# Performance work log

Measured on AMD Instinct MI355X. Metric: run time of the kernel, lower is better.

## Reference

```python
"""Hybrid bidirectional encoder trunk: DEPTH post-norm (DeepNorm) layers.

Each layer:
  h = x @ w_in                        single combined projection (B,S,2304), columns
                                      split among three parallel head groups:
    A  2-D neighbourhood attention on the (ROWS x GRID_W) token grid, 4 heads,
       8x16 clamped window, learned per-head 2-D relative-position bias
    B  sliding-window grouped-query attention (+-128 tokens), 8 q / 2 kv heads,
       learned per-head sink logit, shared T5 relative-position bias
    C  differential attention, 4 heads (q1,q2,k1,k2 of width 32, v of width 64),
       learned lambda, per-head RMS sub-norm, shared T5 relative-position bias
  m = concat(A, B, C) @ w_out         (B,S,1024)
  x = LayerNorm(alpha * x + m)
  x = LayerNorm(alpha * x + relu(x @ w_ff1)^2 @ w_ff2)
An input LayerNorm precedes the first layer so every sub-layer reads a normalised stream.
Input x: (BATCH, SEQ, D_MODEL) float32. Output: (BATCH, SEQ, D_MODEL).
"""
import math
import jax, jax.numpy as jnp
from jax import lax
import numpy as np

D_MODEL = 1024
BATCH = 4
SEQ = 8192
DEPTH = 2

GRID_W = 64
HEAD_DIM = 64
NA_HEADS = 4
NA_WIN_ROWS = 8
NA_WIN_COLS = 16
SW_HEADS = 8
SW_KV_HEADS = 2
SW_WINDOW = 128
SW_BLOCK = 128
DIFF_HEADS = 4
DIFF_QK_DIM = HEAD_DIM // 2
DIFF_V_DIM = HEAD_DIM
DIFF_BLOCK = 128
D_FF = 4 * D_MODEL
N_BUCKETS = 32
MAX_DISTANCE = 128
LN_EPS = 1e-5
NEG = -1e30

A_W = NA_HEADS * HEAD_DIM
B_Q_W = SW_HEADS * HEAD_DIM
B_KV_W = SW_KV_HEADS * HEAD_DIM
C_QK_W = DIFF_HEADS * 2 * DIFF_QK_DIM
C_V_W = DIFF_HEADS * DIFF_V_DIM
IN_SPLITS = (A_W, A_W, A_W, B_Q_W, B_KV_W, B_KV_W, C_QK_W, C_QK_W, C_V_W)
IS_VALUE = (0, 0, 1, 0, 0, 1, 0, 0, 1)
IN_WIDTH = A_W * 3 + B_Q_W + 2 * B_KV_W + 2 * C_QK_W + C_V_W
MIX_WIDTH = A_W + B_Q_W + C_V_W


def layer_norm(x, g, b):
    xf = x.astype(jnp.float32)
    mu = jnp.mean(xf, axis=-1, keepdims=True)
    xc = xf - mu
    var = jnp.mean(xc * xc, axis=-1, keepdims=True)
    y = xc * lax.rsqrt(var + LN_EPS) * g.astype(jnp.float32) + b.astype(jnp.float32)
    return y.astype(x.dtype)


def t5_bucket(rel):
    """Bidirectional T5 bucket of relative offset rel = key_pos - query_pos."""
    nb = N_BUCKETS // 2
    max_exact = nb // 2
    n = jnp.abs(rel)
    nf = jnp.maximum(n, 1).astype(jnp.float32)
    large = max_exact + (jnp.log(nf / max_exact) / math.log(MAX_DISTANCE / max_exact)
                         * (nb - max_exact)).astype(jnp.int32)
    large = jnp.minimum(large, nb - 1)
    return jnp.where(rel > 0, nb, 0) + jnp.where(n < max_exact, n, large)


def neighbourhood_attention(q, k, v, rpb):
    """q,k,v: (B,S,H,D); rpb: (H, 2*NA_WIN_ROWS-1, 2*NA_WIN_COLS-1)."""
    b, s, h, d = q.shape
    rows = s // GRID_W
    wr = min(NA_WIN_ROWS, rows)
    qg = q.reshape(b, rows, GRID_W, h, d)
    kg = k.reshape(b, rows, GRID_W, h, d)
    vg = v.reshape(b, rows, GRID_W, h, d)
    r = jnp.arange(rows)
    row_start = jnp.clip(r - wr // 2, 0, rows - wr)
    row_idx = row_start[:, None] + jnp.arange(wr)[None, :]
    k_rows = kg[:, row_idx]
    v_rows = vg[:, row_idx]
    c = jnp.arange(GRID_W)
    col_start = jnp.clip(c - NA_WIN_COLS // 2, 0, GRID_W - NA_WIN_COLS)
    col_off = c[None, :] - col_start[:, None]
    col_mask = (col_off >= 0) & (col_off < NA_WIN_COLS)
    dr = row_idx - r[:, None]
    dc = jnp.clip(c[None, :] - c[:, None], -(NA_WIN_COLS - 1), NA_WIN_COLS - 1)
    bias = rpb[:, dr + NA_WIN_ROWS - 1][..., dc + NA_WIN_COLS - 1]
    bias = bias.transpose(0, 1, 3, 2, 4).astype(jnp.float32)
    scores = jnp.einsum('brqhd,brwkhd->bhrqwk', qg, k_rows).astype(jnp.float32) * (d ** -0.5)
    scores = jnp.where(col_mask[:, None, :], scores + bias[None], NEG)
    sh = scores.shape
    p = jax.nn.softmax(scores.reshape(sh[:-2] + (sh[-2] * sh[-1],)), axis=-1).reshape(sh)
    out = jnp.einsum('bhrqwk,brwkhd->brqhd', p.astype(v.dtype), v_rows)
    return out.reshape(b, s, h, d)


def sliding_window_gqa(q, k, v, sink, bias_table):
    """q: (B,S,Hq,D); k,v: (B,S,Hkv,D); sink: (Hq,); bias_table: (N_BUCKETS, Hq)."""
    b, s, hq, d = q.shape
    hkv = k.shape[2]
    g = hq // hkv
    nblk = s // SW_BLOCK
    pad = ((0, 0), (SW_BLOCK, SW_BLOCK), (0, 0), (0, 0))
    kp = jnp.pad(k, pad).reshape(b, nblk + 2, SW_BLOCK, hkv, d)
    vp = jnp.pad(v, pad).reshape(b, nblk + 2, SW_BLOCK, hkv, d)
    k_band = jnp.concatenate([kp[:, :-2], kp[:, 1:-1], kp[:, 2:]], axis=2)
    v_band = jnp.concatenate([vp[:, :-2], vp[:, 1:-1], vp[:, 2:]], axis=2)
    qb = q.reshape(b, nblk, SW_BLOCK, hkv, g, d)
    scores = jnp.einsum('bnqhgd,bnkhd->bnhgqk', qb, k_band).astype(jnp.float32) * (d ** -0.5)
    qi = jnp.arange(SW_BLOCK)
    kj = jnp.arange(3 * SW_BLOCK) - SW_BLOCK
    rel = kj[None, :] - qi[:, None]
    bias = bias_table[t5_bucket(rel)].astype(jnp.float32)
    bias = bias.transpose(2, 0, 1).reshape(hkv, g, SW_BLOCK, 3 * SW_BLOCK)
    kpos = jnp.arange(nblk)[:, None] * SW_BLOCK + kj[None, :]
    valid = ((jnp.abs(rel) <= SW_WINDOW)[None]
             & ((kpos >= 0) & (kpos < s))[:, None, :])
    scores = jnp.where(valid[None, :, None, None], scores + bias, NEG)
    sink_col = jnp.broadcast_to(sink.astype(jnp.float32).reshape(hkv, g, 1, 1),
                                scores.shape[:-1] + (1,))
    p = jax.nn.softmax(jnp.concatenate([scores, sink_col], axis=-1), axis=-1)[..., :-1]
    out = jnp.einsum('bnhgqk,bnkhd->bnqhgd', p.astype(v.dtype), v_band)
    return out.reshape(b, s, hq, d)


def differential_attention(q, k, v, lam_q, lam_k, subln_g, bias_table, lam_init):
    """q,k: (B,S,H,2,Dqk); v: (B,S,H,Dv); lam_q,lam_k: (2,Dqk); subln_g: (Dv,);
    bias_table: (N_BUCKETS, H)."""
    b, s, h, _, dqk = q.shape
    nblk = s // DIFF_BLOCK
    scale = dqk ** -0.5
    lqf = lam_q.astype(jnp.float32)
    lkf = lam_k.astype(jnp.float32)
    lam = (jnp.exp(jnp.sum(lqf[0] * lkf[0])) - jnp.exp(jnp.sum(lqf[1] * lkf[1]))
           + lam_init)
    kpos = jnp.arange(s)
    qb = jnp.moveaxis(q.reshape(b, nblk, DIFF_BLOCK, h, 2, dqk), 1, 0)

    def block(args):
        q_blk, i = args
        qpos = i * DIFF_BLOCK + jnp.arange(DIFF_BLOCK)
        rel = kpos[None, :] - qpos[:, None]
        bias = jnp.moveaxis(bias_table[t5_bucket(rel)], -1, 0).astype(jnp.float32)
        scores = jnp.einsum('bqhmd,bkhmd->bhmqk', q_blk, k).astype(jnp.float32) * scale
        p = jax.nn.softmax(scores + bias[None, :, None], axis=-1)
        attn = p[:, :, 0] - lam * p[:, :, 1]
        return jnp.einsum('bhqk,bkhd->bqhd', attn.astype(v.dtype), v)

    out = lax.map(block, (qb, jnp.arange(nblk)))
    out = jnp.moveaxis(out, 0, 1).reshape(b, s, h, v.shape[-1])
    of = out.astype(jnp.float32)
    of = of * lax.rsqrt(jnp.mean(of * of, axis=-1, keepdims=True) + LN_EPS)
    of = of * subln_g.astype(jnp.float32) * (1.0 - lam_init)
    return of.astype(v.dtype)


def setup_inputs(seed: int = 0) -> dict:
    key = jax.random.key(seed)
    ks = jax.random.split(key, 20)
    beta = (8 * DEPTH) ** -0.25
    nrm = jax.random.normal
    col_scale = jnp.concatenate([
        jnp.full((w,), beta if isv else 1.0, jnp.float32) for w, isv in zip(IN_SPLITS, IS_VALUE)])
    x = nrm(ks[0], (BATCH, SEQ, D_MODEL), jnp.float32)
    ln_in_g = 1.0 + 0.02 * nrm(ks[1], (D_MODEL,), jnp.float32)
    ln_in_b = 0.02 * nrm(ks[2], (D_MODEL,), jnp.float32)
    t5_table = 0.2 * nrm(ks[3], (N_BUCKETS, SW_HEADS + DIFF_HEADS), jnp.float32)
    w_in = nrm(ks[4], (DEPTH, D_MODEL, IN_WIDTH), jnp.float32) * (D_MODEL ** -0.5) * col_scale
    w_out = nrm(ks[5], (DEPTH, MIX_WIDTH, D_MODEL), jnp.float32) * (MIX_WIDTH ** -0.5) * beta
    na_rpb = 0.2 * nrm(ks[6], (DEPTH, NA_HEADS, 2 * NA_WIN_ROWS - 1, 2 * NA_WIN_COLS - 1), jnp.float32)
    sw_sink = 0.5 * nrm(ks[7], (DEPTH, SW_HEADS), jnp.float32)
    diff_lam_q = 0.1 * nrm(ks[8], (DEPTH, 2, DIFF_QK_DIM), jnp.float32)
    diff_lam_k = 0.1 * nrm(ks[9], (DEPTH, 2, DIFF_QK_DIM), jnp.float32)
    diff_subln_g = 1.0 + 0.02 * nrm(ks[10], (DEPTH, DIFF_V_DIM), jnp.float32)
    ln_mix_g = 1.0 + 0.02 * nrm(ks[11], (DEPTH, D_MODEL), jnp.float32)
    ln_mix_b = 0.02 * nrm(ks[12], (DEPTH, D_MODEL), jnp.float32)
    w_ff1 = nrm(ks[13], (DEPTH, D_MODEL, D_FF), jnp.float32) * (D_MODEL ** -0.5)
    w_ff2 = nrm(ks[14], (DEPTH, D_FF, D_MODEL), jnp.float32) * (D_FF ** -0.5) * beta
    ln_ff_g = 1.0 + 0.02 * nrm(ks[15], (DEPTH, D_MODEL), jnp.float32)
    ln_ff_b = 0.02 * nrm(ks[16], (DEPTH, D_MODEL), jnp.float32)
    return {"x": x, "ln_in_g": ln_in_g, "ln_in_b": ln_in_b, "t5_table": t5_table,
            "w_in": w_in, "w_out": w_out, "na_rpb": na_rpb, "sw_sink": sw_sink,
            "diff_lam_q": diff_lam_q, "diff_lam_k": diff_lam_k, "diff_subln_g": diff_subln_g,
            "ln_mix_g": ln_mix_g, "ln_mix_b": ln_mix_b, "w_ff1": w_ff1, "w_ff2": w_ff2,
            "ln_ff_g": ln_ff_g, "ln_ff_b": ln_ff_b}


def reference(x, ln_in_g, ln_in_b, t5_table, w_in, w_out, na_rpb, sw_sink,
              diff_lam_q, diff_lam_k, diff_subln_g, ln_mix_g, ln_mix_b,
              w_ff1, w_ff2, ln_ff_g, ln_ff_b):
    alpha = (2 * DEPTH) ** 0.25
    b, s, _ = x.shape
    split_points = np.cumsum(IN_SPLITS)[:-1].tolist()
    sw_table = t5_table[:, :SW_HEADS]
    diff_table = t5_table[:, SW_HEADS:]
    x = layer_norm(x, ln_in_g, ln_in_b)
    for l in range(DEPTH):
        lam_init = 0.8 - 0.6 * math.exp(-0.3 * l)
        proj = x @ w_in[l]
        qa, ka, va, qb, kb, vb, qc, kc, vc = jnp.split(proj, split_points, axis=-1)
        oa = neighbourhood_attention(
            qa.reshape(b, s, NA_HEADS, HEAD_DIM), ka.reshape(b, s, NA_HEADS, HEAD_DIM),
            va.reshape(b, s, NA_HEADS, HEAD_DIM), na_rpb[l])
        ob = sliding_window_gqa(
            qb.reshape(b, s, SW_HEADS, HEAD_DIM), kb.reshape(b, s, SW_KV_HEADS, HEAD_DIM),
            vb.reshape(b, s, SW_KV_HEADS, HEAD_DIM), sw_sink[l], sw_table)
        oc = differential_attention(
            qc.reshape(b, s, DIFF_HEADS, 2, DIFF_QK_DIM), kc.reshape(b, s, DIFF_HEADS, 2, DIFF_QK_DIM),
            vc.reshape(b, s, DIFF_HEADS, DIFF_V_DIM), diff_lam_q[l], diff_lam_k[l],
            diff_subln_g[l], diff_table, lam_init)
        mix = jnp.concatenate([oa.reshape(b, s, A_W), ob.reshape(b, s, B_Q_W),
                               oc.reshape(b, s, C_V_W)], axis=-1) @ w_out[l]
        x = layer_norm(alpha * x + mix, ln_mix_g[l], ln_mix_b[l])
        hdn = jax.nn.relu(x @ w_ff1[l])
        x = layer_norm(alpha * x + (hdn * hdn) @ w_ff2[l], ln_ff_g[l], ln_ff_b[l])
    return x
```

## Files before the change

kernel.hip:

```cpp
#include <hip/hip_runtime.h>
#include <hip/hip_cooperative_groups.h>
#include <cstdio>
#include <cstdint>
namespace cg = cooperative_groups;
namespace pg8 {
#define PG8_LAS __attribute__((address_space(3)))
typedef unsigned short bf16_t;
typedef short bf16x8 __attribute__((ext_vector_type(8)));
typedef float f32x4 __attribute__((ext_vector_type(4)));
typedef unsigned u32x4 __attribute__((ext_vector_type(4)));
constexpr int BM = 256, BK = 64, HALF = 128, HTB = HALF * BK * 2  , STAGE_BYTES = 8 * HTB, NXCD = 8, WGM = 8;

__host__ __device__ __forceinline__ int lds_byte(int r, int c) { const int st = (r >> 4) * 2 + (c >> 5), rr = r & 15, cc = c & 31, ob = rr * 64 + cc * 2; return st * 1024 + (ob ^ (((ob >> 9) & 1) << 5)); }
__host__ __device__ __forceinline__ void stage_rc(int b, int& R, int& C) { const int st = b / 1024, sb = b % 1024, swz = sb ^ (((sb >> 9) & 1) << 5); R = (st >> 1) * 16 + swz / 64; C = (st & 1) * 32 + (swz % 64) / 2; }
__host__ __device__ __forceinline__ int perm32(int rho) { const int n = rho >> 4, i = rho & 15; return 8 * (i >> 2) + 4 * n + (i & 3); }

struct Unit { int pm, pn; };
struct Gemm { const bf16_t* A; const bf16_t* Bt; int M, N, K; };

struct StaticOrder {
    int nM, nN, nwg, G, c;
    __host__ __device__ void init(int M, int N, int G_, int c_) { nM = M / BM; nN = N / BM; nwg = nM * nN; G = G_; c = c_; }
    __host__ __device__ bool next(int i, Unit& u) const {
        const long L = (long)i * G + c; if (L >= nwg) return false;
// ... 186 lines not shown
constexpr size_t WS_X = 48 * MiB;
constexpr size_t WS_XN = 176 * MiB;
constexpr size_t WS_H = 240 * MiB;
constexpr size_t WS_PROJ = 240 * MiB;
constexpr size_t WS_MIX = 384 * MiB;
constexpr size_t WS_END = 496 * MiB;

namespace att {
typedef short bf16x8 __attribute__((ext_vector_type(8)));
typedef short s16x4 __attribute__((ext_vector_type(4)));
typedef float f32x16 __attribute__((ext_vector_type(16)));
typedef unsigned u32x2 __attribute__((ext_vector_type(2)));
constexpr int PITCH = NPROJ;
constexpr int SLOTB = 16384, NSLOT = 3;
constexpr int L_RING = 0, L_SCR = 49152, L_LUTB = 81920, L_LUTC = 94208, L_RPB = 98560, L_PAR = 106240, L_END = 106752;
constexpr int LUTB_W = 383, LUTC_W = 257;
constexpr float NEGBIG = -1e30f;
constexpr int THR = 6;
__device__ __forceinline__ int crow(int r, int hi) { return (r & 3) + 8 * (r >> 2) + 4 * hi; }
__device__ __forceinline__ void glds16(const void* gsrc, unsigned lds_dst) { unsigned keep;
    asm volatile("s_mov_b32 %0, m0\n\ts_mov_b32 m0, %2\n\ts_nop 0\n\tglobal_load_lds_dwordx4 %1, off\n\ts_mov_b32 m0, %0" : "=&s"(keep) : "v"(gsrc), "s"(lds_dst) : "memory"); }
typedef float f32x2_t __attribute__((ext_vector_type(2))); typedef __bf16 bf16x2_t __attribute__((ext_vector_type(2)));
__device__ __forceinline__ unsigned cvtpk(float lo, float hi) { f32x2_t v = {lo, hi}; bf16x2_t b = __builtin_convertvector(v, bf16x2_t); return __builtin_bit_cast(unsigned, b); }
typedef short v4i16_t __attribute__((ext_vector_type(4)));
__device__ __forceinline__ s16x4 vtr(const LAS char* p) { return __builtin_bit_cast(s16x4, __builtin_amdgcn_ds_read_tr16_b64_v4i16((LAS v4i16_t*)p)); }
__device__ __forceinline__ float swapmax(float m) { auto rr = __builtin_amdgcn_permlane32_swap(__float_as_uint(m), __float_as_uint(m), false, false); return fmaxf(__uint_as_float(rr[0]), __uint_as_float(rr[1])); }
__device__ __forceinline__ float swapsum(float m) { auto rr = __builtin_amdgcn_permlane32_swap(__float_as_uint(m), __float_as_uint(m), false, false); return __uint_as_float(rr[0]) + __uint_as_float(rr[1]); }
__device__ __forceinline__ int t5_bucket(int rel) {
    const int n = rel < 0 ? -rel : rel;
    const int b = n < 8 ? n : n < 12 ? 8 : n < 16 ? 9 : n < 23 ? 10 : n < 32 ? 11 : n < 46 ? 12 : n < 64 ? 13 : n < 91 ? 14 : 15;
    return b + (rel > 0 ? 16 : 0);
}
__device__ __forceinline__ void build_tables(LAS char* lds, const float* t5, const float* rpb, const float* sink, const float* lq, const float* lk, const float* g, int layer) {
    const int tid = threadIdx.x;
    LAS float* lutB = (LAS float*)(lds + L_LUTB); LAS float* lutC = (LAS float*)(lds + L_LUTC); LAS float* rp = (LAS float*)(lds + L_RPB); LAS float* par = (LAS float*)(lds + L_PAR);
    for (int i = tid; i < 8 * LUTB_W; i += 512) { const int h = i / LUTB_W, rel = i % LUTB_W - 191; const int a = rel < 0 ? -rel : rel;
        lutB[i] = a <= 128 ? t5[t5_bucket(rel) * 12 + h] * LOG2E : NEGBIG; }
    for (int i = tid; i < 4 * LUTC_W; i += 512) { const int h = i / LUTC_W, rel = i % LUTC_W - 128; lutC[i] = t5[t5_bucket(rel) * 12 + 8 + h] * LOG2E; }
    for (int i = tid; i < 4 * 15 * 31; i += 512) rp[i] = rpb[i] * LOG2E;
    if (tid < 64) {
        const int l = tid; float p0 = 0.f, p1 = 0.f;
        if (l < 32) { p0 = lq[l] * lk[l]; p1 = lq[32 + l] * lk[32 + l]; }
#pragma unroll
        for (int o = 1; o < 64; o <<= 1) { p0 += __shfl_xor(p0, o); p1 += __shfl_xor(p1, o); }
        const float lam_init = layer == 0 ? 0.2f : 0.35550906759097f;
        if (l == 0) { par[0] = expf(p0) - expf(p1) + lam_init; par[1] = 1.f - lam_init; }
        if (l < 8) par[8 + l] = sink[l] * LOG2E;
        par[16 + l] = g[l];
    }
    LDS_WAIT(); __syncthreads();
}

template <int MODE> __device__ __forceinline__ void attn_unit(LAS char* lds, const bf16* PROJ, bf16* MIX, int b, int hh, int blk) {
    int tid_ = threadIdx.x; asm volatile("" : "+v"(tid_));
    const int tid = tid_, lane = tid & 63, r32 = lane & 31, hi = lane >> 5; const int wid = __builtin_amdgcn_readfirstlane(tid >> 6);
    constexpr int KS = (MODE == 2) ? 2 : 4;
    const long rowbase = (long)b * SEQ;
    int qrow0, qcol, kcol, vcol, ocol, t0, t1, kc0 = 0, myl = 0, hq = hh;
    if (MODE == 0) { const int r = 4 * blk + (wid >> 1); qrow0 = 64 * r + 32 * (wid & 1); qcol = hh * 64; kcol = 256 + hh * 64; vcol = 512 + hh * 64; ocol = hh * 64;
        const int lo = min(max(4 * blk - 4, 0), 120), hi_ = min(max(4 * blk - 1, 0), 120); t0 = lo; t1 = hi_ + 8; myl = min(max(r - 4, 0), 120); }
    else if (MODE == 1) { hq = hh * 4 + (wid >> 1); qrow0 = 64 * blk + 32 * (wid & 1); qcol = 768 + hq * 64; kcol = 1280 + hh * 64; vcol = 1408 + hh * 64; ocol = 256 + hq * 64;
        t0 = max(0, blk - 2); t1 = min(SEQ / 64, blk + 3); }
    else { const int m = wid >> 2; qrow0 = 128 * blk + 32 * (wid & 3); qcol = 1536 + hh * 64 + 32 * m; kcol = 1792 + hh * 64; vcol = 2048 + hh * 64; ocol = 768 + hh * 64; kc0 = 4 * m; t0 = 0; t1 = SEQ / 64; }
    const LAS float* lutB = (const LAS float*)(lds + L_LUTB); const LAS float* lutC = (const LAS float*)(lds + L_LUTC); const LAS float* rp = (const LAS float*)(lds + L_RPB); const LAS float* par = (const LAS float*)(lds + L_PAR);
    const bf16* ksrc = PROJ + (rowbase + lane) * PITCH + kcol + wid * 8;
    const bf16* vsrc = PROJ + (rowbase + 16 * (wid & 3) + (lane >> 2)) * PITCH + vcol + (wid >> 2) * 32 + (lane & 3) * 8;
    const unsigned ring0 = (unsigned)(uintptr_t)(lds + L_RING);
    const unsigned kdst = ring0 + wid * 1024, vdst = ring0 + 8192 + wid * 1024;
#define DMA_TILE(t, slot) do { glds16(ksrc + (long)(t) * 64 * PITCH, (unsigned)__builtin_amdgcn_readfirstlane(kdst + (slot) * SLOTB)); glds16(vsrc + (long)(t) * 64 * PITCH, (unsigned)__builtin_amdgcn_readfirstlane(vdst + (slot) * SLOTB)); } while (0)
    bf16x8 qr[KS];
    { const bf16* qp = PROJ + (rowbase + qrow0 + r32) * PITCH + qcol + 8 * hi;
#pragma unroll
      for (int ks = 0; ks < KS; ++ks) qr[ks] = *(const bf16x8*)(qp + 16 * ks); }
    DMA_TILE(t0, 0); if (t0 + 1 < t1) DMA_TILE(t0 + 1, 1);
    float mhat = 0.f, lsum = 0.f; f32x16 o[2]; o[0] = f32x16{}; o[1] = f32x16{};
    bool first = true;
    if (MODE == 1) { mhat = par[8 + hq]; lsum = hi == 0 ? 1.f : 0.f; first = false; }
// ... 78 lines not shown
#pragma unroll
        for (int d0 = 0; d0 < 2; ++d0)
#pragma unroll
            for (int g4 = 0; g4 < 4; ++g4) { u32x2 w; w.x = cvtpk(o[d0][4 * g4], o[d0][4 * g4 + 1]); w.y = cvtpk(o[d0][4 * g4 + 2], o[d0][4 * g4 + 3]); *(u32x2*)(orow + 32 * d0 + 8 * g4) = w; }
        LDS_WAIT(); __builtin_amdgcn_s_barrier(); asm volatile("" ::: "memory");
    } else {
        LAS float* scr = (LAS float*)(lds + L_SCR) + (wid & 3) * 2048 + lane;
        if (wid >= 4) {
#pragma unroll
            for (int d0 = 0; d0 < 2; ++d0)
#pragma unroll
                for (int r = 0; r < 16; ++r) scr[(d0 * 16 + r) * 64] = o[d0][r];
        }
        LDS_WAIT(); __builtin_amdgcn_s_barrier(); asm volatile("" ::: "memory");
        if (wid < 4) {
            const float lam = par[0], gs = par[1]; float ss = 0.f;
#pragma unroll
            for (int d0 = 0; d0 < 2; ++d0)
#pragma unroll
                for (int r = 0; r < 16; ++r) { const float d = o[d0][r] - lam * scr[(d0 * 16 + r) * 64]; o[d0][r] = d; ss += d * d; }
            ss = swapsum(ss);
            const float rs = gs / sqrtf(ss * (1.f / 64.f) + LN_EPS);
#pragma unroll
            for (int d0 = 0; d0 < 2; ++d0)
#pragma unroll
                for (int g4 = 0; g4 < 4; ++g4) { const int dv = 32 * d0 + 8 * g4 + 4 * hi; float v[4];
#pragma unroll
                    for (int j = 0; j < 4; ++j) v[j] = o[d0][4 * g4 + j] * rs * par[16 + dv + j];
                    u32x2 w; w.x = cvtpk(v[0], v[1]); w.y = cvtpk(v[2], v[3]); *(u32x2*)(orow + 32 * d0 + 8 * g4) = w; }
        }
        LDS_WAIT(); __builtin_amdgcn_s_barrier(); asm volatile("" ::: "memory");
    }
}
}

struct Args { const float* in[17]; float* out; unsigned char* ws; int ph_lo, ph_hi; int coop; int pad; };
constexpr int LDS_BYTES = 147456;
constexpr int N_PHASES = 1 + 7 * DEPTH;

__device__ __forceinline__ float wave_sum(float v) {
#pragma unroll
    for (int o = 1; o < 64; o <<= 1) v += __shfl_xor(v, o);
    return v;
}
__device__ __forceinline__ void transpose_item(const float* W, int K, int N, bf16* WT, LAS float* scr, int item, int lane) {
    const int nblk = N / 32, kb = item / nblk, nb = item % nblk, k0 = 64 * kb, n0 = 32 * nb;
#pragma unroll 8
    for (int i = 0; i < 32; ++i) { const int kk = 2 * i + (lane >> 5); scr[kk * 33 + (lane & 31)] = W[(size_t)(k0 + kk) * N + n0 + (lane & 31)]; }
    LDS_WAIT(); asm volatile("" ::: "memory");
    const int c = lane & 7;
#pragma unroll
    for (int j = 0; j < 4; ++j) { const int n = (lane >> 3) + 8 * j; const LAS float* s = scr + (8 * c) * 33 + n;
        v4u o; o.x = pk2(s[0 * 33], s[1 * 33]); o.y = pk2(s[2 * 33], s[3 * 33]); o.z = pk2(s[4 * 33], s[5 * 33]); o.w = pk2(s[6 * 33], s[7 * 33]);
        *(v4u*)(WT + (size_t)(n0 + n) * K + k0 + 8 * c) = o; }
    LDS_WAIT(); asm volatile("" ::: "memory");
}
__device__ __forceinline__ void ln_row(const float* xrow, const float* g, const float* bta, float* orow, bf16* brow, int lane) {
    const f32x4* xr = (const f32x4*)xrow + lane;
    f32x4 v[4]; float s = 0.f;
#pragma unroll
    for (int j = 0; j < 4; ++j) { v[j] = xr[64 * j]; s += (v[j].x + v[j].y) + (v[j].z + v[j].w); }
    const float mean = wave_sum(s) * (1.f / DM); float s2 = 0.f;
#pragma unroll
    for (int j = 0; j < 4; ++j) { v[j] = v[j] - mean; s2 += (v[j].x * v[j].x + v[j].y * v[j].y) + (v[j].z * v[j].z + v[j].w * v[j].w); }
    const float rstd = 1.f / sqrtf(wave_sum(s2) * (1.f / DM) + LN_EPS);
    f32x4* o4 = (f32x4*)orow + lane; unsigned long long* o8 = (unsigned long long*)brow + lane;
#pragma unroll
    for (int j = 0; j < 4; ++j) { const f32x4 gg = ((const f32x4*)g)[lane + 64 * j], bb = ((const f32x4*)bta)[lane + 64 * j];
        const f32x4 y = v[j] * rstd * gg + bb; o4[64 * j] = y;
        o8[64 * j] = (unsigned long long)pk2(y.x, y.y) | ((unsigned long long)pk2(y.z, y.w) << 32); }
}

__global__ void __launch_bounds__(NWAVES * 64, 2) mega_fwd(Args args) {
    extern __shared__ __attribute__((aligned(16))) unsigned char lds_raw[];
    LAS unsigned char* lds = (LAS unsigned char*)lds_raw;
    const int tid = threadIdx.x, lane = tid & 63, wave = __builtin_amdgcn_readfirstlane(tid >> 6);
    const int G = gridDim.x, bx = blockIdx.x; const int vcu = (G % 8 == 0) ? (bx % 8) * (G / 8) + bx / 8 : bx;
    typedef const __attribute__((address_space(4))) Args* kargp_t;
    kargp_t ap = (kargp_t)__builtin_amdgcn_kernarg_segment_ptr();
#define FRESH() asm volatile("" : "+s"(ap))
#define WSP(T, off) ((T*)(ap->ws + (off)))
    const float alpha = 1.4142135623730951f;
    const int gw = vcu * NWAVES + wave, NGW = G * NWAVES;
    const int lo = ap->ph_lo, hi = ap->ph_hi; const bool coop = ap->coop != 0;
#define IN(k) (lo <= (k) && (k) < hi)
#define SEAM(k) do { if (IN(k) && IN((k) + 1) && coop) cg::this_grid().sync(); } while (0)
    if (IN(0)) {
        FRESH(); const float* x_in = ap->in[0]; const float* ln_in_g = ap->in[1]; const float* ln_in_b = ap->in[2];
        const float* w_in = ap->in[4]; const float* w_out = ap->in[5]; const float* w_ff1 = ap->in[13]; const float* w_ff2 = ap->in[14];
        bf16* WIN = WSP(bf16, WS_WIN); bf16* WOUT = WSP(bf16, WS_WOUT); bf16* WFF1 = WSP(bf16, WS_WFF1); bf16* WFF2 = WSP(bf16, WS_WFF2); float* X = WSP(float, WS_X); bf16* XN = WSP(bf16, WS_XN);
        LAS float* scr = (LAS float*)(lds + wave * 16384);
        constexpr int I_IN = (DM / 64) * (NPROJ / 32), I_OUT = (DM / 64) * (DM / 32), I_F1 = (DM / 64) * (FF / 32), I_F2 = (FF / 64) * (DM / 32), I_L = I_IN + I_OUT + I_F1 + I_F2;
        for (int it = gw; it < DEPTH * I_L; it += NGW) {
            const int l = it / I_L; int r = it % I_L;
            if (r < I_IN) { transpose_item(w_in + (size_t)l * DM * NPROJ, DM, NPROJ, WIN + (size_t)l * DM * NPROJ, scr, r, lane); continue; } r -= I_IN;
            if (r < I_OUT) { transpose_item(w_out + (size_t)l * DM * DM, DM, DM, WOUT + (size_t)l * DM * DM, scr, r, lane); continue; } r -= I_OUT;
            if (r < I_F1) { transpose_item(w_ff1 + (size_t)l * DM * FF, DM, FF, WFF1 + (size_t)l * DM * FF, scr, r, lane); continue; } r -= I_F1;
            transpose_item(w_ff2 + (size_t)l * DM * FF, FF, DM, WFF2 + (size_t)l * DM * FF, scr, r, lane);
        }
        for (int m = gw; m < MTOK; m += NGW) ln_row(x_in + (size_t)m * DM, ln_in_g, ln_in_b, X + (size_t)m * DM, XN + (size_t)m * DM, lane);
    }
    SEAM(0);
#pragma unroll
    for (int l = 0; l < DEPTH; ++l) {
        const int p0 = 1 + 7 * l;
        if (IN(p0)) {
            FRESH(); pg8::Gemm g{WSP(bf16, WS_XN), WSP(bf16, WS_WIN) + (size_t)l * DM * NPROJ, MTOK, NPROJ, DM}; pg8::StaticOrder S; S.init(MTOK, NPROJ, G, bx);
            pg8::EpiBf<0> E{WSP(bf16, WS_PROJ), NPROJ, 0.125f * LOG2E, 0.17677669529663687f * LOG2E};
            pg8::gemm_phase<pg8::EpiBf<0>, pg8::StaticOrder, true, true>(lds, g, S, E);
        }
        SEAM(p0);
        if (IN(p0 + 1)) {
            FRESH(); att::build_tables((LAS char*)lds, ap->in[3], ap->in[6] + (size_t)l * 4 * 15 * 31, ap->in[7] + l * 8, ap->in[8] + l * 64, ap->in[9] + l * 64, ap->in[10] + l * 64, l);
            const bf16* PROJ = WSP(bf16, WS_PROJ); bf16* MIX = WSP(bf16, WS_MIX);
            if (G == 256) {
                for (int i = 0; i < 4; ++i) att::attn_unit<2>((LAS char*)lds, PROJ, MIX, (vcu >> 4) >> 2, (vcu >> 4) & 3, 4 * (vcu & 15) + i);
                for (int i = 0; i < 4; ++i) att::attn_unit<1>((LAS char*)lds, PROJ, MIX, (vcu >> 5) >> 1, (vcu >> 5) & 1, 4 * (vcu & 31) + i);
                for (int i = 0; i < 2; ++i) att::attn_unit<0>((LAS char*)lds, PROJ, MIX, (vcu >> 4) >> 2, (vcu >> 4) & 3, 2 * (vcu & 15) + i);
            }
        }
        SEAM(p0 + 1);
        if (IN(p0 + 2)) {
            FRESH(); pg8::Gemm g{WSP(bf16, WS_MIX), WSP(bf16, WS_WOUT) + (size_t)l * DM * DM, MTOK, DM, DM}; pg8::StaticOrder S; S.init(MTOK, DM, G, bx);
            pg8::EpiResid E{WSP(float, WS_X), ap->out, DM, alpha};
            pg8::gemm_phase<pg8::EpiResid, pg8::StaticOrder, true, true>(lds, g, S, E);
        }
        SEAM(p0 + 2);
        if (IN(p0 + 3)) {
            FRESH(); const float* Y = ap->out; const float* gg = ap->in[11] + l * DM; const float* bb = ap->in[12] + l * DM; float* X = WSP(float, WS_X); bf16* XN = WSP(bf16, WS_XN);
            for (int m = gw; m < MTOK; m += NGW) ln_row(Y + (size_t)m * DM, gg, bb, X + (size_t)m * DM, XN + (size_t)m * DM, lane);
        }
        SEAM(p0 + 3);
        if (IN(p0 + 4)) {
            FRESH(); pg8::Gemm g{WSP(bf16, WS_XN), WSP(bf16, WS_WFF1) + (size_t)l * DM * FF, MTOK, FF, DM}; pg8::StaticOrder S; S.init(MTOK, FF, G, bx);
            pg8::EpiBf<1> E{WSP(bf16, WS_H), FF, 1.f, 1.f};
            pg8::gemm_phase<pg8::EpiBf<1>, pg8::StaticOrder, true, true>(lds, g, S, E);
        }
        SEAM(p0 + 4);
        if (IN(p0 + 5)) {
            FRESH(); pg8::Gemm g{WSP(bf16, WS_H), WSP(bf16, WS_WFF2) + (size_t)l * DM * FF, MTOK, DM, FF}; pg8::StaticOrder S; S.init(MTOK, DM, G, bx);
            pg8::EpiResid E{WSP(float, WS_X), ap->out, DM, alpha};
            pg8::gemm_phase<pg8::EpiResid, pg8::StaticOrder, true, true>(lds, g, S, E);
        }
        SEAM(p0 + 5);
        if (IN(p0 + 6)) {
            FRESH(); float* Y = ap->out; const float* gg = ap->in[15] + l * DM; const float* bb = ap->in[16] + l * DM; bf16* XN = WSP(bf16, WS_XN);
            float* dst = (l == DEPTH - 1) ? Y : WSP(float, WS_X);
            for (int m = gw; m < MTOK; m += NGW) ln_row(Y + (size_t)m * DM, gg, bb, dst + (size_t)m * DM, XN + (size_t)m * DM, lane);
        }
        SEAM(p0 + 6);
    }
#undef IN
#undef SEAM
}

#ifndef MK_N_LAUNCHES
#define MK_N_LAUNCHES 1
#endif
extern "C" void kernel_launch(void* const* d_in, const int* in_sizes, int n_in, void* d_out, int out_size, void* d_ws, size_t ws_size, hipStream_t stream) {
    static int grid = 0;
    if (grid == 0) {
        if (n_in != 17 || in_sizes[0] != MTOK * DM || out_size != MTOK * DM || ws_size < WS_END) { fprintf(stderr, "kernel_launch: unexpected shapes (n_in %d, in0 %d, out %d, ws %zu); nothing launched\n", n_in, n_in > 0 ? in_sizes[0] : -1, out_size, ws_size); grid = -1; return; }
        int dev = 0, cus = 0, per_cu = 0;
        if (hipGetDevice(&dev) != hipSuccess || hipDeviceGetAttribute(&cus, hipDeviceAttributeMultiprocessorCount, dev) != hipSuccess) { grid = -1; return; }
        if (hipFuncSetAttribute((const void*)mega_fwd, hipFuncAttributeMaxDynamicSharedMemorySize, LDS_BYTES) != hipSuccess) { fprintf(stderr, "kernel_launch: hipFuncSetAttribute failed\n"); grid = -1; return; }
        if (hipOccupancyMaxActiveBlocksPerMultiprocessor(&per_cu, (const void*)mega_fwd, NWAVES * 64, LDS_BYTES) != hipSuccess || per_cu < 1) { fprintf(stderr, "kernel_launch: occupancy query says %d blocks per CU\n", per_cu); (void)hipGetLastError(); grid = -1; return; }
        grid = cus;
        if (grid != 256) fprintf(stderr, "kernel_launch: %d CUs (the attention phase is dealt for 256 workgroups)\n", grid);
    }
    if (grid < 0) return;
    Args a{};
    for (int i = 0; i < 17; ++i) a.in[i] = (const float*)d_in[i];
    a.out = (float*)d_out; a.ws = (unsigned char*)d_ws;
#if MK_N_LAUNCHES == 1
    a.ph_lo = 0; a.ph_hi = N_PHASES; a.coop = 1;
    void* kargs[] = {&a};
    hipError_t e = hipLaunchCooperativeKernel((const void*)mega_fwd, dim3(grid), dim3(NWAVES * 64), kargs, LDS_BYTES, stream);
    if (e != hipSuccess) fprintf(stderr, "kernel_launch: cooperative launch failed: %s (grid %d)\n", hipGetErrorString(e), grid);
#else
// ... 7 lines not shown
```

Baseline: 3.913 ms.

## Add dedicated pipelined differential-attention unit with full-sequence K/V ring and lazy rescaling

Replaces the generic MODE-2 differential attention path with a specialized routine that streams K/V tiles across the full sequence through a three-slot LDS ring filled by direct global-to-LDS loads. It interleaves MFMA, exp2 and V transposed reads under explicit scheduling barriers. Softmax uses a lazy max-rescale, rescaling only when the running sum grows large, and computes the row sum with an MFMA against a ones vector. Far-field T5 bias is folded into a constant accumulator init, so only the near band looks up the bias table. Also swaps shuffles for ds_bpermute, rematerializes the lane id, and adds PROBE repetition macros that are inactive by default. The main risks are numerical drift from the lazy rescaling and added register pressure.

Measured after the change: 3.590 ms. 8.2% less time.

```diff
diff --git a/kernel.hip b/kernel.hip
--- a/kernel.hip
+++ b/kernel.hip
@@ -242,7 +242,7 @@
     return b + (rel > 0 ? 16 : 0);
 }
 __device__ __forceinline__ void build_tables(LAS char* lds, const float* t5, const float* rpb, const float* sink, const float* lq, const float* lk, const float* g, int layer) {
-    const int tid = threadIdx.x;
+    int tid = threadIdx.x; asm volatile("" : "+v"(tid));
     LAS float* lutB = (LAS float*)(lds + L_LUTB); LAS float* lutC = (LAS float*)(lds + L_LUTC); LAS float* rp = (LAS float*)(lds + L_RPB); LAS float* par = (LAS float*)(lds + L_PAR);
     for (int i = tid; i < 8 * LUTB_W; i += 512) { const int h = i / LUTB_W, rel = i % LUTB_W - 191; const int a = rel < 0 ? -rel : rel;
         lutB[i] = a <= 128 ? t5[t5_bucket(rel) * 12 + h] * LOG2E : NEGBIG; }
@@ -252,7 +252,7 @@
         const int l = tid; float p0 = 0.f, p1 = 0.f;
         if (l < 32) { p0 = lq[l] * lk[l]; p1 = lq[32 + l] * lk[32 + l]; }
 #pragma unroll
-        for (int o = 1; o < 64; o <<= 1) { p0 += __shfl_xor(p0, o); p1 += __shfl_xor(p1, o); }
+        for (int o = 1; o < 64; o <<= 1) { p0 += __builtin_bit_cast(float, __builtin_amdgcn_ds_bpermute((l ^ o) << 2, __builtin_bit_cast(int, p0))); p1 += __builtin_bit_cast(float, __builtin_amdgcn_ds_bpermute((l ^ o) << 2, __builtin_bit_cast(int, p1))); }
         const float lam_init = layer == 0 ? 0.2f : 0.35550906759097f;
         if (l == 0) { par[0] = expf(p0) - expf(p1) + lam_init; par[1] = 1.f - lam_init; }
         if (l < 8) par[8 + l] = sink[l] * LOG2E;
@@ -397,15 +397,177 @@
         LDS_WAIT(); __builtin_amdgcn_s_barrier(); asm volatile("" ::: "memory");
     }
 }
+
+#define SBAR() __builtin_amdgcn_sched_barrier(0)
+#define WAIT_BAR(N) asm volatile("s_waitcnt vmcnt(" #N ") lgkmcnt(0)\n\ts_barrier" ::: "memory")
+__device__ __forceinline__ void attn_unit_c(LAS char* lds, const bf16* PROJ, bf16* MIX, int b, int hh, int blk) {
+    int tid_ = threadIdx.x; asm volatile("" : "+v"(tid_));
+    const int tid = tid_, lane = tid & 63, r32 = lane & 31, hi = lane >> 5; const int wid = __builtin_amdgcn_readfirstlane(tid >> 6);
+    constexpr int NT = SEQ / 64, KRB = 8192;
+    const long rowbase = (long)b * SEQ;
+    const int m = wid >> 2, qrow0 = 128 * blk + 32 * (wid & 3), qcol = 1536 + hh * 64 + 32 * m, kcol = 1792 + hh * 64, vcol = 2048 + hh * 64, ocol = 768 + hh * 64;
+    const LAS float* lutC = (const LAS float*)(lds + L_LUTC) + hh * LUTC_W; const LAS float* par = (const LAS float*)(lds + L_PAR);
+    const bf16* ksrc = PROJ + (rowbase + lane) * PITCH + kcol + wid * 8;
+    const bf16* vsrc = PROJ + (rowbase + 16 * (wid & 3) + (lane >> 2)) * PITCH + vcol + (wid >> 2) * 32 + (lane & 3) * 8;
+    const unsigned kr0 = (unsigned)(uintptr_t)(lds + L_RING), vr0 = kr0 + 3 * KRB;
+    const unsigned kdst = kr0 + wid * 1024, vdst = vr0 + wid * 1024;
+#define DMA_K(t, so) glds16(ksrc + (long)(t) * 64 * PITCH, (unsigned)__builtin_amdgcn_readfirstlane(kdst + (so)))
+#define DMA_V(t, so) glds16(vsrc + (long)(t) * 64 * PITCH, (unsigned)__builtin_amdgcn_readfirstlane(vdst + (so)))
+    bf16x8 qr[2];
+    { const bf16* qp = PROJ + (rowbase + qrow0 + r32) * PITCH + qcol + 8 * hi; qr[0] = *(const bf16x8*)(qp); qr[1] = *(const bf16x8*)(qp + 16); }
+    DMA_K(0, 0); DMA_V(0, 0); DMA_K(1, KRB); DMA_K(2, 2 * KRB);
+    const LAS char* kp0 = lds + L_RING + (4 * m + hi) * 1024 + r32 * 16;
+    const LAS char* vp0 = lds + L_RING + 3 * KRB + ((lane >> 4) & 1) * 32 + (lane & 3) * 8 + (4 * hi + ((lane & 15) >> 2)) * 64;
+    const float cL = lutC[0], cR = lutC[256];
+    float mhat = 0.f, cside; int side;
+    f32x16 o[2]; o[0] = f32x16{}; o[1] = f32x16{}; f32x16 lacc = f32x16{};
+    f32x16 cfar; bf16x8 kf[4];
+    const bf16x8 ones = {0x3F80, 0x3F80, 0x3F80, 0x3F80, 0x3F80, 0x3F80, 0x3F80, 0x3F80};
+#define SIDE_OF(t) ((64 * (t) - qrow0) <= -154 ? 0 : ((64 * (t) - qrow0) >= 122 ? 2 : 1))
+#define SET_CFAR() do { const float c_ = cside - mhat; _Pragma("unroll") for (int r = 0; r < 16; ++r) cfar[r] = c_; asm volatile("" : "+v"(cfar)); } while (0)
+#define KLOAD(so) do { kf[0] = *(const LAS bf16x8*)(kp0 + (so)); kf[1] = *(const LAS bf16x8*)(kp0 + (so) + 512); kf[2] = *(const LAS bf16x8*)(kp0 + (so) + 2048); kf[3] = *(const LAS bf16x8*)(kp0 + (so) + 2560); } while (0)
+#define NEAR_BIAS(C0, C1, t) do { const int lb = 64 * (t) - qrow0 - r32 + 4 * hi + 128; \
+        _Pragma("unroll") for (int r = 0; r < 16; ++r) { const int c_r = (r & 3) + 8 * (r >> 2); C0[r] += lutC[min(max(lb + c_r, 0), 256)]; C1[r] += lutC[min(max(lb + c_r + 32, 0), 256)]; } } while (0)
+#define ROWMAX(C0, C1, rm) do { float a_ = fmaxf(C0[0], C1[0]), b_ = fmaxf(C0[1], C1[1]); \
+        _Pragma("unroll") for (int r = 2; r < 16; r += 2) { a_ = fmaxf(fmaxf(a_, C0[r]), C1[r]); b_ = fmaxf(fmaxf(b_, C0[r + 1]), C1[r + 1]); } rm = swapmax(fmaxf(a_, b_)); } while (0)
+    f32x16 pA0, pA1, pB0, pB1;
+    WAIT_BAR(3);
+    side = SIDE_OF(0); cside = side == 0 ? cL : (side == 2 ? cR : 0.f); SET_CFAR();
+    KLOAD(0);
+    pA0 = __builtin_amdgcn_mfma_f32_32x32x16_bf16(kf[0], qr[0], cfar, 0, 0, 0); pA1 = __builtin_amdgcn_mfma_f32_32x32x16_bf16(kf[1], qr[0], cfar, 0, 0, 0);
+    pA0 = __builtin_amdgcn_mfma_f32_32x32x16_bf16(kf[2], qr[1], pA0, 0, 0, 0); pA1 = __builtin_amdgcn_mfma_f32_32x32x16_bf16(kf[3], qr[1], pA1, 0, 0, 0);
+    if (side == 1) NEAR_BIAS(pA0, pA1, 0);
+    { float rm; ROWMAX(pA0, pA1, rm); mhat = rm;
+#pragma unroll
+      for (int r = 0; r < 16; ++r) { pA0[r] = __builtin_amdgcn_exp2f(pA0[r] - rm); pA1[r] = __builtin_amdgcn_exp2f(pA1[r] - rm); }
+      SET_CFAR(); }
+    WAIT_BAR(0);
+    DMA_K(3, 0); DMA_V(1, KRB);
+    KLOAD(KRB);
+    WAIT_BAR(2);
+    int sl_prev = 0, sl_cur = KRB, sl_next = 2 * KRB;
+#define ROT() do { sl_prev = sl_cur; sl_cur = sl_next; sl_next = (sl_next == 2 * KRB) ? 0 : sl_next + KRB; } while (0)
+#define PKW(P, B) cvtpk(P[B], P[B + 1])
+#define PIN(x) asm volatile("" : "+v"(x))
+#define EX(v) __builtin_amdgcn_exp2f(v)
+#define VRD(i) do { vlo[i] = vtr(vp_ + ((i) >> 2) * 4096 + ((i) & 3) * 1024); vhi[i] = vtr(vp_ + ((i) >> 2) * 4096 + ((i) & 3) * 1024 + 512); } while (0)
+#define VFR(i) (bf16x8){vlo[i][0], vlo[i][1], vlo[i][2], vlo[i][3], vhi[i][0], vhi[i][1], vhi[i][2], vhi[i][3]}
+#define PAF(k) __builtin_bit_cast(bf16x8, pw##k)
+#define GAPA(MF, W0, W1, W2, W3, PW) do { MF; W0; W1; W2; W3; PIN(PW); SBAR(); } while (0)
+#define GAPB3(MF, X, B) do { MF; X[B] = EX(X[B]); X[B + 1] = EX(X[B + 1]); X[B + 2] = EX(X[B + 2]); PIN(X); SBAR(); } while (0)
+#define GAPB2(MF, X, B) do { MF; X[B] = EX(X[B]); X[B + 1] = EX(X[B + 1]); PIN(X); SBAR(); } while (0)
+#define KRD(G, j) do { if (G) { kf[j] = *(const LAS bf16x8*)(kp0 + sl_next + ((j) >> 1) * 2048 + ((j) & 1) * 512); SBAR(); } } while (0)
+#define MFL(k) lacc = __builtin_amdgcn_mfma_f32_32x32x16_bf16(ones, PAF(k), lacc, 0, 0, 0)
+#define MFO(d, i, k) o[d] = __builtin_amdgcn_mfma_f32_32x32x16_bf16(VFR(i), PAF(k), o[d], 0, 0, 0)
+#define LAZY(P0, P1) do { if (__builtin_expect(__any(lacc[0] > 16777216.f), 0)) { const int e_ = lacc[0] > 16777216.f ? (int)((__float_as_uint(lacc[0]) >> 23) & 255u) - 127 : 0; \
+        const float f_ = __uint_as_float((unsigned)(127 - e_) << 23); mhat += (float)e_; \
+        _Pragma("unroll") for (int r = 0; r < 16; ++r) { o[0][r] *= f_; o[1][r] *= f_; lacc[r] *= f_; P0[r] *= f_; P1[r] *= f_; } SET_CFAR(); } } while (0)
+#define STEP(C0, C1, P0, P1, t, GK, GV, GL) do { SBAR(); \
+    { const int ns_ = SIDE_OF(t); if (ns_ != side) { side = ns_; cside = side == 0 ? cL : (side == 2 ? cR : 0.f); SET_CFAR(); } } \
+    LAZY(P0, P1); \
+    const LAS char* vp_ = vp0 + sl_prev; s16x4 vlo[8], vhi[8]; v4u pw0, pw1, pw2, pw3; \
+    VRD(0); VRD(4); SBAR(); \
+    GAPA(C0 = __builtin_amdgcn_mfma_f32_32x32x16_bf16(kf[0], qr[0], cfar, 0, 0, 0), pw0[0] = PKW(P0, 0), pw0[1] = PKW(P0, 2), pw0[2] = PKW(P0, 4), pw0[3] = PKW(P0, 6), pw0); \
+    VRD(1); VRD(5); SBAR(); \
+    GAPA(C1 = __builtin_amdgcn_mfma_f32_32x32x16_bf16(kf[1], qr[0], cfar, 0, 0, 0), pw1[0] = PKW(P0, 8), pw1[1] = PKW(P0, 10), pw1[2] = PKW(P0, 12), pw1[3] = PKW(P0, 14), pw1); \
+    VRD(2); VRD(6); SBAR(); \
+    GAPA(C0 = __builtin_amdgcn_mfma_f32_32x32x16_bf16(kf[2], qr[1], C0, 0, 0, 0), pw2[0] = PKW(P1, 0), pw2[1] = PKW(P1, 2), pw2[2] = PKW(P1, 4), pw2[3] = PKW(P1, 6), pw2); \
+    VRD(3); VRD(7); SBAR(); \
+    GAPA(C1 = __builtin_amdgcn_mfma_f32_32x32x16_bf16(kf[3], qr[1], C1, 0, 0, 0), pw3[0] = PKW(P1, 8), pw3[1] = PKW(P1, 10), pw3[2] = PKW(P1, 12), pw3[3] = PKW(P1, 14), pw3); \
+    if (GK) DMA_K((t) + 3, sl_cur); if (GV) DMA_V((t) + 1, sl_next); \
+    if (side == 1) NEAR_BIAS(C0, C1, t); \
+    SBAR(); \
+    GAPB3(MFO(0, 0, 0), C0, 0); GAPB3(MFO(1, 4, 0), C0, 3); GAPB2(MFL(0), C0, 6); \
+    KRD(GL, 0); GAPB3(MFO(0, 1, 1), C0, 8); KRD(GL, 1); GAPB3(MFO(1, 5, 1), C0, 11); GAPB2(MFL(1), C0, 14); \
+    KRD(GL, 2); GAPB3(MFO(0, 2, 2), C1, 0); KRD(GL, 3); GAPB3(MFO(1, 6, 2), C1, 3); GAPB2(MFL(2), C1, 6); \
+    GAPB3(MFL(3), C1, 8); GAPB3(MFO(0, 3, 3), C1, 11); GAPB2(MFO(1, 7, 3), C1, 14); \
+    } while (0)
+    int t = 1;
+    for (; t + 5 < NT; t += 2) {
+        STEP(pB0, pB1, pA0, pA1, t, true, true, true);     WAIT_BAR(2); ROT();
+        STEP(pA0, pA1, pB0, pB1, t + 1, true, true, true); WAIT_BAR(2); ROT();
+    }
+#define ENDW(tt) do { if ((tt) + 3 < NT) { WAIT_BAR(2); } else if ((tt) + 2 < NT) { WAIT_BAR(1); } else { WAIT_BAR(0); } } while (0)
+    for (; t + 1 < NT; t += 2) {
+        STEP(pB0, pB1, pA0, pA1, t, (t + 3 < NT), (t + 1 < NT), (t + 1 < NT));         ENDW(t);     ROT();
+        STEP(pA0, pA1, pB0, pB1, t + 1, (t + 4 < NT), (t + 2 < NT), (t + 2 < NT));     ENDW(t + 1); ROT();
+    }
+    STEP(pB0, pB1, pA0, pA1, NT - 1, false, false, false);
+    { LAZY(pB0, pB1);
+      const v4u pw0 = {PKW(pB0, 0), PKW(pB0, 2), PKW(pB0, 4), PKW(pB0, 6)}, pw1 = {PKW(pB0, 8), PKW(pB0, 10), PKW(pB0, 12), PKW(pB0, 14)};
+      const v4u pw2 = {PKW(pB1, 0), PKW(pB1, 2), PKW(pB1, 4), PKW(pB1, 6)}, pw3 = {PKW(pB1, 8), PKW(pB1, 10), PKW(pB1, 12), PKW(pB1, 14)};
+      const LAS char* vp_ = vp0 + sl_cur;
+#pragma unroll
+      for (int k4 = 0; k4 < 4; ++k4) { const v4u pw_ = k4 == 0 ? pw0 : k4 == 1 ? pw1 : k4 == 2 ? pw2 : pw3; const bf16x8 pf_ = __builtin_bit_cast(bf16x8, pw_);
+          lacc = __builtin_amdgcn_mfma_f32_32x32x16_bf16(ones, pf_, lacc, 0, 0, 0);
+#pragma unroll
+          for (int d0 = 0; d0 < 2; ++d0) { const s16x4 lo = vtr(vp_ + d0 * 4096 + k4 * 1024), hi4 = vtr(vp_ + d0 * 4096 + k4 * 1024 + 512);
+              const bf16x8 vfr = {lo[0], lo[1], lo[2], lo[3], hi4[0], hi4[1], hi4[2], hi4[3]};
+              o[d0] = __builtin_amdgcn_mfma_f32_32x32x16_bf16(vfr, pf_, o[d0], 0, 0, 0); } } }
+#undef STEP
+#undef PIN
+#undef EX
+#undef VRD
+#undef VFR
+#undef PAF
+#undef GAPA
+#undef GAPB3
+#undef GAPB2
+#undef MFL
+#undef MFO
+#undef LAZY
+#undef KRD
+#undef ENDW
+#undef ROT
+#undef PKW
+#undef DMA_K
+#undef DMA_V
+#undef KLOAD
+#undef NEAR_BIAS
+#undef ROWMAX
+#undef SET_CFAR
+#undef SIDE_OF
+    const float inv = 1.f / lacc[0];
+#pragma unroll
+    for (int r = 0; r < 16; ++r) { o[0][r] *= inv; o[1][r] *= inv; }
+    bf16* orow = MIX + (rowbase + qrow0 + r32) * DM + ocol + 4 * hi;
+    LAS float* scr = (LAS float*)(lds + L_SCR) + (wid & 3) * 2048 + lane;
+    if (wid >= 4) {
+#pragma unroll
+        for (int d0 = 0; d0 < 2; ++d0)
+#pragma unroll
+            for (int r = 0; r < 16; ++r) scr[(d0 * 16 + r) * 64] = o[d0][r];
+    }
+    LDS_WAIT(); __builtin_amdgcn_s_barrier(); asm volatile("" ::: "memory");
+    if (wid < 4) {
+        const float lam = par[0], gs = par[1]; float ss = 0.f;
+#pragma unroll
+        for (int d0 = 0; d0 < 2; ++d0)
+#pragma unroll
+            for (int r = 0; r < 16; ++r) { const float d = o[d0][r] - lam * scr[(d0 * 16 + r) * 64]; o[d0][r] = d; ss += d * d; }
+        ss = swapsum(ss);
+        const float rs = gs / sqrtf(ss * (1.f / 64.f) + LN_EPS);
+#pragma unroll
+        for (int d0 = 0; d0 < 2; ++d0)
+#pragma unroll
+            for (int g4 = 0; g4 < 4; ++g4) { const int dv = 32 * d0 + 8 * g4 + 4 * hi; float v[4];
+#pragma unroll
+                for (int j = 0; j < 4; ++j) v[j] = o[d0][4 * g4 + j] * rs * par[16 + dv + j];
+                u32x2 w; w.x = cvtpk(v[0], v[1]); w.y = cvtpk(v[2], v[3]); *(u32x2*)(orow + 32 * d0 + 8 * g4) = w; }
+    }
+    LDS_WAIT(); __builtin_amdgcn_s_barrier(); asm volatile("" ::: "memory");
+}
+#undef SBAR
+#undef WAIT_BAR
 }
 
 struct Args { const float* in[17]; float* out; unsigned char* ws; int ph_lo, ph_hi; int coop; int pad; };
 constexpr int LDS_BYTES = 147456;
 constexpr int N_PHASES = 1 + 7 * DEPTH;
 
-__device__ __forceinline__ float wave_sum(float v) {
-#pragma unroll
-    for (int o = 1; o < 64; o <<= 1) v += __shfl_xor(v, o);
+__device__ __forceinline__ float wave_sum(float v, int lane) {
+#pragma unroll
+    for (int o = 1; o < 64; o <<= 1) v += __builtin_bit_cast(float, __builtin_amdgcn_ds_bpermute((lane ^ o) << 2, __builtin_bit_cast(int, v)));
     return v;
 }
 __device__ __forceinline__ void transpose_item(const float* W, int K, int N, bf16* WT, LAS float* scr, int item, int lane) {
@@ -425,10 +587,10 @@
     f32x4 v[4]; float s = 0.f;
 #pragma unroll
     for (int j = 0; j < 4; ++j) { v[j] = xr[64 * j]; s += (v[j].x + v[j].y) + (v[j].z + v[j].w); }
-    const float mean = wave_sum(s) * (1.f / DM); float s2 = 0.f;
+    const float mean = wave_sum(s, lane) * (1.f / DM); float s2 = 0.f;
 #pragma unroll
     for (int j = 0; j < 4; ++j) { v[j] = v[j] - mean; s2 += (v[j].x * v[j].x + v[j].y * v[j].y) + (v[j].z * v[j].z + v[j].w * v[j].w); }
-    const float rstd = 1.f / sqrtf(wave_sum(s2) * (1.f / DM) + LN_EPS);
+    const float rstd = 1.f / sqrtf(wave_sum(s2, lane) * (1.f / DM) + LN_EPS);
     f32x4* o4 = (f32x4*)orow + lane; unsigned long long* o8 = (unsigned long long*)brow + lane;
 #pragma unroll
     for (int j = 0; j < 4; ++j) { const f32x4 gg = ((const f32x4*)g)[lane + 64 * j], bb = ((const f32x4*)bta)[lane + 64 * j];
@@ -436,10 +598,14 @@
         o8[64 * j] = (unsigned long long)pk2(y.x, y.y) | ((unsigned long long)pk2(y.z, y.w) << 32); }
 }
 
+#ifndef PROBE
+#define PROBE 0
+#endif
+#define REP(k) for (int rep_ = 0; rep_ < ((PROBE == (k)) ? 2 : 1); ++rep_)
 __global__ void __launch_bounds__(NWAVES * 64, 2) mega_fwd(Args args) {
     extern __shared__ __attribute__((aligned(16))) unsigned char lds_raw[];
     LAS unsigned char* lds = (LAS unsigned char*)lds_raw;
-    const int tid = threadIdx.x, lane = tid & 63, wave = __builtin_amdgcn_readfirstlane(tid >> 6);
+    const int wave = __builtin_amdgcn_readfirstlane(threadIdx.x >> 6);
     const int G = gridDim.x, bx = blockIdx.x; const int vcu = (G % 8 == 0) ? (bx % 8) * (G / 8) + bx / 8 : bx;
     typedef const __attribute__((address_space(4))) Args* kargp_t;
     kargp_t ap = (kargp_t)__builtin_amdgcn_kernarg_segment_ptr();
@@ -449,21 +615,21 @@
     const int gw = vcu * NWAVES + wave, NGW = G * NWAVES;
     const int lo = ap->ph_lo, hi = ap->ph_hi; const bool coop = ap->coop != 0;
 #define IN(k) (lo <= (k) && (k) < hi)
-#define SEAM(k) do { if (IN(k) && IN((k) + 1) && coop) cg::this_grid().sync(); } while (0)
+#define SEAM(k) do { if (IN(k) && IN((k) + 1) && coop) { REP(7) cg::this_grid().sync(); } } while (0)
     if (IN(0)) {
-        FRESH(); const float* x_in = ap->in[0]; const float* ln_in_g = ap->in[1]; const float* ln_in_b = ap->in[2];
+        FRESH(); int lane = threadIdx.x & 63; asm volatile("" : "+v"(lane)); const float* x_in = ap->in[0]; const float* ln_in_g = ap->in[1]; const float* ln_in_b = ap->in[2];
         const float* w_in = ap->in[4]; const float* w_out = ap->in[5]; const float* w_ff1 = ap->in[13]; const float* w_ff2 = ap->in[14];
         bf16* WIN = WSP(bf16, WS_WIN); bf16* WOUT = WSP(bf16, WS_WOUT); bf16* WFF1 = WSP(bf16, WS_WFF1); bf16* WFF2 = WSP(bf16, WS_WFF2); float* X = WSP(float, WS_X); bf16* XN = WSP(bf16, WS_XN);
         LAS float* scr = (LAS float*)(lds + wave * 16384);
         constexpr int I_IN = (DM / 64) * (NPROJ / 32), I_OUT = (DM / 64) * (DM / 32), I_F1 = (DM / 64) * (FF / 32), I_F2 = (FF / 64) * (DM / 32), I_L = I_IN + I_OUT + I_F1 + I_F2;
-        for (int it = gw; it < DEPTH * I_L; it += NGW) {
+        REP(8) for (int it = gw; it < DEPTH * I_L; it += NGW) {
             const int l = it / I_L; int r = it % I_L;
             if (r < I_IN) { transpose_item(w_in + (size_t)l * DM * NPROJ, DM, NPROJ, WIN + (size_t)l * DM * NPROJ, scr, r, lane); continue; } r -= I_IN;
             if (r < I_OUT) { transpose_item(w_out + (size_t)l * DM * DM, DM, DM, WOUT + (size_t)l * DM * DM, scr, r, lane); continue; } r -= I_OUT;
             if (r < I_F1) { transpose_item(w_ff1 + (size_t)l * DM * FF, DM, FF, WFF1 + (size_t)l * DM * FF, scr, r, lane); continue; } r -= I_F1;
             transpose_item(w_ff2 + (size_t)l * DM * FF, FF, DM, WFF2 + (size_t)l * DM * FF, scr, r, lane);
         }
-        for (int m = gw; m < MTOK; m += NGW) ln_row(x_in + (size_t)m * DM, ln_in_g, ln_in_b, X + (size_t)m * DM, XN + (size_t)m * DM, lane);
+        REP(9) for (int m = gw; m < MTOK; m += NGW) ln_row(x_in + (size_t)m * DM, ln_in_g, ln_in_b, X + (size_t)m * DM, XN + (size_t)m * DM, lane);
     }
     SEAM(0);
 #pragma unroll
@@ -472,44 +638,44 @@
         if (IN(p0)) {
             FRESH(); pg8::Gemm g{WSP(bf16, WS_XN), WSP(bf16, WS_WIN) + (size_t)l * DM * NPROJ, MTOK, NPROJ, DM}; pg8::StaticOrder S; S.init(MTOK, NPROJ, G, bx);
             pg8::EpiBf<0> E{WSP(bf16, WS_PROJ), NPROJ, 0.125f * LOG2E, 0.17677669529663687f * LOG2E};
-            pg8::gemm_phase<pg8::EpiBf<0>, pg8::StaticOrder, true, true>(lds, g, S, E);
+            REP(3) pg8::gemm_phase<pg8::EpiBf<0>, pg8::StaticOrder, true, true>(lds, g, S, E);
         }
         SEAM(p0);
         if (IN(p0 + 1)) {
             FRESH(); att::build_tables((LAS char*)lds, ap->in[3], ap->in[6] + (size_t)l * 4 * 15 * 31, ap->in[7] + l * 8, ap->in[8] + l * 64, ap->in[9] + l * 64, ap->in[10] + l * 64, l);
             const bf16* PROJ = WSP(bf16, WS_PROJ); bf16* MIX = WSP(bf16, WS_MIX);
             if (G == 256) {
-                for (int i = 0; i < 4; ++i) att::attn_unit<2>((LAS char*)lds, PROJ, MIX, (vcu >> 4) >> 2, (vcu >> 4) & 3, 4 * (vcu & 15) + i);
-                for (int i = 0; i < 4; ++i) att::attn_unit<1>((LAS char*)lds, PROJ, MIX, (vcu >> 5) >> 1, (vcu >> 5) & 1, 4 * (vcu & 31) + i);
-                for (int i = 0; i < 2; ++i) att::attn_unit<0>((LAS char*)lds, PROJ, MIX, (vcu >> 4) >> 2, (vcu >> 4) & 3, 2 * (vcu & 15) + i);
+                REP(1) for (int i = 0; i < 4; ++i) att::attn_unit_c((LAS char*)lds, PROJ, MIX, (vcu >> 4) >> 2, (vcu >> 4) & 3, 4 * (vcu & 15) + i);
+                REP(2) for (int i = 0; i < 4; ++i) att::attn_unit<1>((LAS char*)lds, PROJ, MIX, (vcu >> 5) >> 1, (vcu >> 5) & 1, 4 * (vcu & 31) + i);
+                REP(2) for (int i = 0; i < 2; ++i) att::attn_unit<0>((LAS char*)lds, PROJ, MIX, (vcu >> 4) >> 2, (vcu >> 4) & 3, 2 * (vcu & 15) + i);
             }
         }
         SEAM(p0 + 1);
         if (IN(p0 + 2)) {
             FRESH(); pg8::Gemm g{WSP(bf16, WS_MIX), WSP(bf16, WS_WOUT) + (size_t)l * DM * DM, MTOK, DM, DM}; pg8::StaticOrder S; S.init(MTOK, DM, G, bx);
             pg8::EpiResid E{WSP(float, WS_X), ap->out, DM, alpha};
-            pg8::gemm_phase<pg8::EpiResid, pg8::StaticOrder, true, true>(lds, g, S, E);
+            REP(4) pg8::gemm_phase<pg8::EpiResid, pg8::StaticOrder, true, true>(lds, g, S, E);
         }
         SEAM(p0 + 2);
         if (IN(p0 + 3)) {
-            FRESH(); const float* Y = ap->out; const float* gg = ap->in[11] + l * DM; const float* bb = ap->in[12] + l * DM; float* X = WSP(float, WS_X); bf16* XN = WSP(bf16, WS_XN);
-            for (int m = gw; m < MTOK; m += NGW) ln_row(Y + (size_t)m * DM, gg, bb, X + (size_t)m * DM, XN + (size_t)m * DM, lane);
+            FRESH(); int lane = threadIdx.x & 63; asm volatile("" : "+v"(lane)); const float* Y = ap->out; const float* gg = ap->in[11] + l * DM; const float* bb = ap->in[12] + l * DM; float* X = WSP(float, WS_X); bf16* XN = WSP(bf16, WS_XN);
+            REP(6) for (int m = gw; m < MTOK; m += NGW) ln_row(Y + (size_t)m * DM, gg, bb, X + (size_t)m * DM, XN + (size_t)m * DM, lane);
         }
         SEAM(p0 + 3);
         if (IN(p0 + 4)) {
             FRESH(); pg8::Gemm g{WSP(bf16, WS_XN), WSP(bf16, WS_WFF1) + (size_t)l * DM * FF, MTOK, FF, DM}; pg8::StaticOrder S; S.init(MTOK, FF, G, bx);
             pg8::EpiBf<1> E{WSP(bf16, WS_H), FF, 1.f, 1.f};
-            pg8::gemm_phase<pg8::EpiBf<1>, pg8::StaticOrder, true, true>(lds, g, S, E);
+            REP(5) pg8::gemm_phase<pg8::EpiBf<1>, pg8::StaticOrder, true, true>(lds, g, S, E);
         }
         SEAM(p0 + 4);
         if (IN(p0 + 5)) {
             FRESH(); pg8::Gemm g{WSP(bf16, WS_H), WSP(bf16, WS_WFF2) + (size_t)l * DM * FF, MTOK, DM, FF}; pg8::StaticOrder S; S.init(MTOK, DM, G, bx);
             pg8::EpiResid E{WSP(float, WS_X), ap->out, DM, alpha};
-            pg8::gemm_phase<pg8::EpiResid, pg8::StaticOrder, true, true>(lds, g, S, E);
+            REP(4) pg8::gemm_phase<pg8::EpiResid, pg8::StaticOrder, true, true>(lds, g, S, E);
         }
         SEAM(p0 + 5);
         if (IN(p0 + 6)) {
-            FRESH(); float* Y = ap->out; const float* gg = ap->in[15] + l * DM; const float* bb = ap->in[16] + l * DM; bf16* XN = WSP(bf16, WS_XN);
+            FRESH(); int lane = threadIdx.x & 63; asm volatile("" : "+v"(lane)); float* Y = ap->out; const float* gg = ap->in[15] + l * DM; const float* bb = ap->in[16] + l * DM; bf16* XN = WSP(bf16, WS_XN);
             float* dst = (l == DEPTH - 1) ? Y : WSP(float, WS_X);
             for (int m = gw; m < MTOK; m += NGW) ln_row(Y + (size_t)m * DM, gg, bb, dst + (size_t)m * DM, XN + (size_t)m * DM, lane);
         }
```
